# Kernel optimization log

Hardware: AMD Instinct MI355X
Metric: run time of the kernel (lower is better)

## Reference

```python
"""Hybrid bidirectional encoder trunk, two layers, applied with shared weights to two request batches.

Inputs: x_prompt (BATCH, SEQ, D_MODEL), x_sample (DEC_BATCH, DEC_SEQ, D_MODEL), plus per-layer weights.
Outputs: (y_prompt (BATCH, SEQ, D_MODEL), y_sample (DEC_BATCH, DEC_SEQ, D_MODEL)).
Even layers: one combined input projection split into bidirectional gated linear attention (GLA, chunked,
low-rank decay gates, 4 heads) and FNet Fourier mixing (4 channel groups), concatenated into one output projection.
Odd layers: grouped-query softmax attention with QK RMS-norm and 2-D axial rotary positions, 128-query blocks.
Every layer is followed by a SwiGLU FFN; all sub-layers are pre-RMSNorm residual.
"""
import jax, jax.numpy as jnp
from jax import lax
import numpy as np

D_MODEL = 1024
BATCH = 8
SEQ = 4096
DEPTH = 2
DEC_BATCH = 8
DEC_SEQ = 2048

GRID_W = 64
NORM_EPS = 1e-6
GLA_HEADS = 4
GLA_DK = 64
GLA_DV = 128
GLA_RANK = 16
GLA_GATE_NORM = 16.0
GLA_CHUNK = 64
FNET_GROUPS = 4
FNET_GW = 128
ATTN_HEADS = 8
KV_HEADS = 2
HEAD_DIM = 128
ROPE_THETA = 10000.0
Q_BLOCK = 128
FFN_HIDDEN = -(-8 * D_MODEL // (3 * 256)) * 256
AB_IN = 2 * GLA_HEADS * GLA_DK + 2 * GLA_HEADS * GLA_DV + 2 * GLA_RANK + FNET_GROUPS * FNET_GW
AB_OUT = GLA_HEADS * GLA_DV + FNET_GROUPS * FNET_GW
C_IN = (ATTN_HEADS + 2 * KV_HEADS) * HEAD_DIM


def rms_norm(x, gain):
    xf = x.astype(jnp.float32)
    y = xf * lax.rsqrt(jnp.mean(xf * xf, axis=-1, keepdims=True) + NORM_EPS)
    return (y * gain.astype(jnp.float32)).astype(x.dtype)


def gla_direction(q, k, v, g):
    b_, s_, h_, dk = q.shape
    dv = v.shape[-1]
    n = s_ // GLA_CHUNK
    qc = q.reshape(b_, n, GLA_CHUNK, h_, dk)
    kc = k.reshape(b_, n, GLA_CHUNK, h_, dk)
    vc = v.reshape(b_, n, GLA_CHUNK, h_, dv)
    gc = g.reshape(b_, n, GLA_CHUNK, h_, dk)
    bcum = jnp.cumsum(gc, axis=2)
    q_in = qc * jnp.exp(bcum)
    k_in = kc * jnp.exp(-bcum)
    lower = jnp.tril(jnp.ones((GLA_CHUNK, GLA_CHUNK), dtype=bool))
    att = jnp.where(lower, jnp.einsum('bnihd,bnjhd->bnhij', q_in, k_in), 0.0)
    o_intra = jnp.einsum('bnhij,bnjhe->bnihe', att, vc)
    b_last = bcum[:, :, -1]
    d_state = jnp.einsum('bnjhd,bnjhe->bnhde', kc * jnp.exp(b_last[:, :, None] - bcum), vc)

    def step(state, inp):
        ds, dec = inp
        return dec[..., None] * state + ds, state

    init = jnp.zeros((b_, h_, dk, dv), jnp.float32)
    _, s_prev = lax.scan(step, init, (jnp.moveaxis(d_state, 1, 0), jnp.moveaxis(jnp.exp(b_last), 1, 0)))
    s_prev = jnp.moveaxis(s_prev, 0, 1)
    o_inter = jnp.einsum('bnihd,bnhde->bnihe', q_in, s_prev)
    return (o_intra + o_inter).reshape(b_, s_, h_, dv)


def ab_mixer(x, norm_g, w_in, up_f, bias_f, up_b, bias_b, out_g, w_out):
    b_, s_, _ = x.shape
    f32 = jnp.float32
    h = rms_norm(x, norm_g)
    sizes = [GLA_HEADS * GLA_DK, GLA_HEADS * GLA_DK, GLA_HEADS * GLA_DV, GLA_HEADS * GLA_DV, GLA_RANK, GLA_RANK]
    cuts = [int(c) for c in np.cumsum(sizes)]
    q, k, v, r, lf, lb, f = jnp.split(h @ w_in, cuts, axis=-1)
    q = q.astype(f32).reshape(b_, s_, GLA_HEADS, GLA_DK) * (GLA_DK ** -0.5)
    k = k.astype(f32).reshape(b_, s_, GLA_HEADS, GLA_DK)
    v = v.astype(f32).reshape(b_, s_, GLA_HEADS, GLA_DV)
    g_f = (jax.nn.log_sigmoid(lf.astype(f32) @ up_f.astype(f32) + bias_f.astype(f32)) / GLA_GATE_NORM).reshape(b_, s_, GLA_HEADS, GLA_DK)
    g_b = (jax.nn.log_sigmoid(lb.astype(f32) @ up_b.astype(f32) + bias_b.astype(f32)) / GLA_GATE_NORM).reshape(b_, s_, GLA_HEADS, GLA_DK)
    o_f = gla_direction(q, k, v, g_f)
    o_b = jnp.flip(gla_direction(jnp.flip(q, 1), jnp.flip(k, 1), jnp.flip(v, 1), jnp.flip(g_b, 1)), 1)
    o = rms_norm(o_f + o_b, out_g).reshape(b_, s_, GLA_HEADS * GLA_DV) * jax.nn.silu(r.astype(f32))
    fg = f.astype(f32).reshape(b_, s_, FNET_GROUPS, FNET_GW)
    fo = jnp.real(jnp.fft.fft2(fg, axes=(1, 3), norm='ortho')).reshape(b_, s_, FNET_GROUPS * FNET_GW)
    mixed = jnp.concatenate([o, fo], axis=-1).astype(x.dtype) @ w_out
    return x + mixed


def axial_angles(s_):
    rows = s_ // GRID_W
    row_idx = jnp.repeat(jnp.arange(rows), GRID_W).astype(jnp.float32)
    col_idx = jnp.tile(jnp.arange(GRID_W), rows).astype(jnp.float32)
    half = HEAD_DIM // 2
    inv = ROPE_THETA ** (-jnp.arange(0, half, 2, dtype=jnp.float32) / half)
    return row_idx[:, None] * inv[None, :], col_idx[:, None] * inv[None, :]


def rope_rotate(x, ang):
    m = ang.shape[-1]
    x1, x2 = x[..., :m], x[..., m:]
    c = jnp.cos(ang)[:, None, :]
    s = jnp.sin(ang)[:, None, :]
    return jnp.concatenate([x1 * c - x2 * s, x2 * c + x1 * s], axis=-1)


def apply_axial_rope(x, ang_row, ang_col):
    half = HEAD_DIM // 2
    xf = x.astype(jnp.float32)
    out = jnp.concatenate([rope_rotate(xf[..., :half], ang_row), rope_rotate(xf[..., half:], ang_col)], axis=-1)
    return out.astype(x.dtype)


def c_mixer(x, norm_g, w_in, qn_g, kn_g, w_out):
    b_, s_, _ = x.shape
    h = rms_norm(x, norm_g)
    q, k, v = jnp.split(h @ w_in, [ATTN_HEADS * HEAD_DIM, (ATTN_HEADS + KV_HEADS) * HEAD_DIM], axis=-1)
    q = rms_norm(q.reshape(b_, s_, ATTN_HEADS, HEAD_DIM), qn_g)
    k = rms_norm(k.reshape(b_, s_, KV_HEADS, HEAD_DIM), kn_g)
    v = v.reshape(b_, s_, KV_HEADS, HEAD_DIM)
    ang_row, ang_col = axial_angles(s_)
    q = apply_axial_rope(q, ang_row, ang_col)
    k = apply_axial_rope(k, ang_row, ang_col)
    group = ATTN_HEADS // KV_HEADS
    nblk = s_ // Q_BLOCK
    qb = jnp.moveaxis(q.reshape(b_, nblk, Q_BLOCK, KV_HEADS, group, HEAD_DIM), 1, 0)
    scale = HEAD_DIM ** -0.5

    def block(qblk):
        sc = jnp.einsum('bqkgd,bskd->bkgqs', qblk, k).astype(jnp.float32) * scale
        pr = jax.nn.softmax(sc, axis=-1).astype(v.dtype)
        return jnp.einsum('bkgqs,bskd->bqkgd', pr, v)

    o = lax.map(block, qb)
    o = jnp.moveaxis(o, 0, 1).reshape(b_, s_, ATTN_HEADS * HEAD_DIM)
    return x + o @ w_out


def swiglu_ffn(x, norm_g, w_gate, w_up, w_down):
    h = rms_norm(x, norm_g)
    return x + (jax.nn.silu(h @ w_gate) * (h @ w_up)) @ w_down


def trunk(x, ab_norm, ab_w_in, gla_up_f, gla_bias_f, gla_up_b, gla_bias_b, gla_out_norm, ab_w_out,
          c_norm, c_w_in, c_q_norm, c_k_norm, c_w_out, ffn_norm, ffn_w_gate, ffn_w_up, ffn_w_down):
    for i in range(DEPTH):
        j = i // 2
        if i % 2 == 0:
            x = ab_mixer(x, ab_norm[j], ab_w_in[j], gla_up_f[j], gla_bias_f[j], gla_up_b[j], gla_bias_b[j],
                         gla_out_norm[j], ab_w_out[j])
        else:
            x = c_mixer(x, c_norm[j], c_w_in[j], c_q_norm[j], c_k_norm[j], c_w_out[j])
        x = swiglu_ffn(x, ffn_norm[i], ffn_w_gate[i], ffn_w_up[i], ffn_w_down[i])
    return x


def setup_inputs(seed: int = 0) -> dict:
    key = jax.random.key(seed)
    ks = jax.random.split(key, 24)
    ne = (DEPTH + 1) // 2
    no = DEPTH // 2
    f32 = jnp.float32

    def nrm(k, shape, scale):
        return jax.random.normal(k, shape, f32) * scale

    def gain(k, shape):
        return 1.0 + 0.01 * jax.random.normal(k, shape, f32)

    return {
        'x_prompt': nrm(ks[0], (BATCH, SEQ, D_MODEL), 1.0),
        'x_sample': nrm(ks[1], (DEC_BATCH, DEC_SEQ, D_MODEL), 1.0),
        'ab_norm': gain(ks[2], (ne, D_MODEL)),
        'ab_w_in': nrm(ks[3], (ne, D_MODEL, AB_IN), D_MODEL ** -0.5),
        'gla_up_f': nrm(ks[4], (ne, GLA_RANK, GLA_HEADS * GLA_DK), GLA_RANK ** -0.5),
        'gla_bias_f': nrm(ks[5], (ne, GLA_HEADS * GLA_DK), 0.1),
        'gla_up_b': nrm(ks[6], (ne, GLA_RANK, GLA_HEADS * GLA_DK), GLA_RANK ** -0.5),
        'gla_bias_b': nrm(ks[7], (ne, GLA_HEADS * GLA_DK), 0.1),
        'gla_out_norm': gain(ks[8], (ne, GLA_DV)),
        'ab_w_out': nrm(ks[9], (ne, AB_OUT, D_MODEL), AB_OUT ** -0.5),
        'c_norm': gain(ks[10], (no, D_MODEL)),
        'c_w_in': nrm(ks[11], (no, D_MODEL, C_IN), D_MODEL ** -0.5),
        'c_q_norm': gain(ks[12], (no, HEAD_DIM)),
        'c_k_norm': gain(ks[13], (no, HEAD_DIM)),
        'c_w_out': nrm(ks[14], (no, ATTN_HEADS * HEAD_DIM, D_MODEL), (ATTN_HEADS * HEAD_DIM) ** -0.5),
        'ffn_norm': gain(ks[15], (DEPTH, D_MODEL)),
        'ffn_w_gate': nrm(ks[16], (DEPTH, D_MODEL, FFN_HIDDEN), D_MODEL ** -0.5),
        'ffn_w_up': nrm(ks[17], (DEPTH, D_MODEL, FFN_HIDDEN), D_MODEL ** -0.5),
        'ffn_w_down': nrm(ks[18], (DEPTH, FFN_HIDDEN, D_MODEL), FFN_HIDDEN ** -0.5),
    }


def reference(x_prompt, x_sample, ab_norm, ab_w_in, gla_up_f, gla_bias_f, gla_up_b, gla_bias_b, gla_out_norm,
              ab_w_out, c_norm, c_w_in, c_q_norm, c_k_norm, c_w_out, ffn_norm, ffn_w_gate, ffn_w_up, ffn_w_down):
    y_prompt = trunk(x_prompt, ab_norm, ab_w_in, gla_up_f, gla_bias_f, gla_up_b, gla_bias_b, gla_out_norm, ab_w_out,
                     c_norm, c_w_in, c_q_norm, c_k_norm, c_w_out, ffn_norm, ffn_w_gate, ffn_w_up, ffn_w_down)
    y_sample = trunk(x_sample, ab_norm, ab_w_in, gla_up_f, gla_bias_f, gla_up_b, gla_bias_b, gla_out_norm, ab_w_out,
                     c_norm, c_w_in, c_q_norm, c_k_norm, c_w_out, ffn_norm, ffn_w_gate, ffn_w_up, ffn_w_down)
    return (y_prompt, y_sample)
```

## Files before the change

### kernel.hip

```cpp
#include <hip/hip_runtime.h>
#include <hip/hip_cooperative_groups.h>
#include <cstdio>
#include <cstdint>
namespace cg = cooperative_groups;
#define DEVI __device__ __forceinline__
namespace pg8 {
#define PG8_LAS __attribute__((address_space(3)))
typedef unsigned short bf16_t;
typedef short bf16x8 __attribute__((ext_vector_type(8)));
typedef float f32x4 __attribute__((ext_vector_type(4)));
typedef unsigned u32x4 __attribute__((ext_vector_type(4)));
constexpr int BM = 256, BK = 64, HALF = 128, HTB = HALF * BK * 2  , STAGE_BYTES = 8 * HTB, NXCD = 8, WGM = 8;

__host__ __device__ __forceinline__ int lds_byte(int r, int c) { const int st = (r >> 4) * 2 + (c >> 5), rr = r & 15, cc = c & 31, ob = rr * 64 + cc * 2; return st * 1024 + (ob ^ (((ob >> 9) & 1) << 5)); }
__host__ __device__ __forceinline__ void stage_rc(int b, int& R, int& C) { const int st = b / 1024, sb = b % 1024, swz = sb ^ (((sb >> 9) & 1) << 5); R = (st >> 1) * 16 + swz / 64; C = (st & 1) * 32 + (swz % 64) / 2; }
__host__ __device__ __forceinline__ int perm32(int rho) { const int n = rho >> 4, i = rho & 15; return 8 * (i >> 2) + 4 * n + (i & 3); }

struct Unit { int pm, pn; };
struct Gemm { const bf16_t* A; const bf16_t* Bt; int M, N, K; };

struct StaticOrder {
    int nM, nN, nwg, G, c;
    __host__ __device__ void init(int M, int N, int G_, int c_) { nM = M / BM; nN = N / BM; nwg = nM * nN; G = G_; c = c_; }
    __host__ __device__ bool next(int i, Unit& u) const {
// ... 190 lines not shown
    DEVI void a_ready(const pg8::Unit&) const {}
    DEVI void done(const pg8::Unit&) const {} };
struct FoldOrder { int G, c;
    DEVI bool next(int i, pg8::Unit& u) const { const int L = i * G + c; if (L >= 384) return false; u.pm = L & 3; u.pn = (L >> 2) + (u.pm >> 1) * 96; return true; }
    DEVI void a_ready(const pg8::Unit&) const {}
    DEVI void done(const pg8::Unit&) const {} };
enum { EM_AB1, EM_AB1T, EM_FNETP, EM_FNETS, EM_RESIN, EM_RES, EM_GLU, EM_QKV };
template <int MODE, bool NEXT = false> struct Epi {
    static constexpr bool PERM = true, AFTER_DRAIN = false;
    bf16_t* O0; bf16_t* O1; bf16_t* O2; float* F0; const float* X0; const float* X1; const float* B0; const float* B1;
    const float* SQI; float* SQO; bf16_t* XBN; const float* GN;
    DEVI float rstd_of(int row) const { return rsqrtf(SQI[row] * (1.f / 1024.f) + EPS); }
    DEVI void operator()(const f32x4 (&acc)[2][2][4][2], const pg8::Unit& u, int wr, int wc, int fr, int fq) const {
        const int rbase = u.pm * 256 + wr * 64 + fr, cb = wc * 32 + 8 * fq;
        f32x4 ga[2][2];
        if constexpr (NEXT) {
#pragma unroll
            for (int bj = 0; bj < 2; ++bj) { ga[bj][0] = *(const f32x4*)(GN + u.pn * 256 + bj * 128 + cb); ga[bj][1] = *(const f32x4*)(GN + u.pn * 256 + bj * 128 + cb + 4); } }
        float rsv[2][4];
        if constexpr (MODE == EM_AB1 || MODE == EM_GLU || MODE == EM_QKV) {
#pragma unroll
            for (int ai = 0; ai < 2; ++ai)
#pragma unroll
                for (int m = 0; m < 4; ++m) rsv[ai][m] = SQI[rbase + ai * 128 + m * 16];
#pragma unroll
            for (int ai = 0; ai < 2; ++ai)
#pragma unroll
                for (int m = 0; m < 4; ++m) rsv[ai][m] = rsqrtf(rsv[ai][m] * (1.f / 1024.f) + EPS);
        }
#pragma unroll
        for (int ai = 0; ai < 2; ++ai)
#pragma unroll
            for (int m = 0; m < 4; ++m) {
                const int row = rbase + ai * 128 + m * 16;
                float rs = 1.f, ssq = 0.f;
                if constexpr (MODE == EM_AB1 || MODE == EM_GLU || MODE == EM_QKV) rs = rsv[ai][m];
                if constexpr (MODE == EM_GLU) {
                    const f32x4 g0 = acc[ai][0][m][0] * rs, g1 = acc[ai][0][m][1] * rs, u0 = acc[ai][1][m][0] * rs, u1 = acc[ai][1][m][1] * rs;
                    f32x4 a, b;
#pragma unroll
                    for (int j = 0; j < 4; ++j) { a[j] = silu(g0[j]) * u0[j]; b[j] = silu(g1[j]) * u1[j]; }
                    *(u32x4*)(O0 + (size_t)row * FFH + u.pn * 128 + cb) = pk8(a, b);
                } else {
#pragma unroll
                    for (int bj = 0; bj < 2; ++bj) {
                        f32x4 v0 = acc[ai][bj][m][0] * rs, v1 = acc[ai][bj][m][1] * rs;
                        const int c = bj * 128 + cb;
                        if constexpr (MODE == EM_AB1) {
                            if (u.pn < 6) { *(u32x4*)(O0 + (size_t)row * 1536 + u.pn * 256 + c) = pk8(v0, v1); }
                            else { const int dir = u.pn - 6; const float* bias = dir ? B1 : B0;
                                const f32x4 b0 = *(const f32x4*)(bias + c), b1 = *(const f32x4*)(bias + c + 4);
                                f32x4 a, b;
#pragma unroll
                                for (int j = 0; j < 4; ++j) { a[j] = logsig(v0[j] + b0[j]) * 0.0625f; b[j] = logsig(v1[j] + b1[j]) * 0.0625f; }
                                float* gp = F0 + (size_t)row * 512 + dir * 256 + c; *(f32x4*)gp = a; *(f32x4*)(gp + 4) = b; }
                        } else if constexpr (MODE == EM_AB1T) {
                            const int cc = row, part = cc >> 9, t0 = (u.pn - 96 * part) * 256;
                            bf16_t* dst;
                            if (t0 < TFP) { const int b = t0 >> 11, s = (t0 & 2047) + c; dst = O0 + (size_t)part * (4096 * 2048) + (size_t)(b * 512 + (cc & 511)) * 2048 + s; }
                            else { const int tt = t0 - TFP, b = tt >> 10, s = (tt & 1023) + c; dst = O1 + (size_t)part * (4096 * 1024) + (size_t)(b * 512 + (cc & 511)) * 1024 + s; }
                            *(u32x4*)dst = pk8(v0, v1);
                        } else if constexpr (MODE == EM_FNETP) {
                            *(u32x4*)(O0 + ((size_t)(u.pn >> 1) * 2048 + row) * 512 + (u.pn & 1) * 256 + c) = pk8(v0, v1);
                        } else if constexpr (MODE == EM_FNETS) {
                            *(u32x4*)(O0 + ((size_t)(u.pn >> 1) * 1024 + row) * 512 + (u.pn & 1) * 256 + c) = pk8(v0, v1);
                        } else if constexpr (MODE == EM_RESIN) {
                            const float* xp = (row < TP ? X0 + (size_t)row * 1024 : X1 + (size_t)(row - TP) * 1024) + u.pn * 256 + c;
                            float* op = F0 + (size_t)row * 1024 + u.pn * 256 + c;
                            const f32x4 x0 = *(const f32x4*)xp + v0, x1 = *(const f32x4*)(xp + 4) + v1;
                            *(f32x4*)op = x0; *(f32x4*)(op + 4) = x1;
                            if constexpr (NEXT) { ssq += (x0[0] * x0[0] + x0[1] * x0[1]) + (x0[2] * x0[2] + x0[3] * x0[3]) + (x1[0] * x1[0] + x1[1] * x1[1]) + (x1[2] * x1[2] + x1[3] * x1[3]);
                                *(u32x4*)(XBN + (size_t)row * 1024 + u.pn * 256 + c) = pk8(x0 * ga[bj][0], x1 * ga[bj][1]); }
                        } else if constexpr (MODE == EM_RES) {
                            float* op = F0 + (size_t)row * 1024 + u.pn * 256 + c;
                            const f32x4 x0 = *(const f32x4*)op + v0, x1 = *(const f32x4*)(op + 4) + v1;
                            *(f32x4*)op = x0; *(f32x4*)(op + 4) = x1;
                            if constexpr (NEXT) { ssq += (x0[0] * x0[0] + x0[1] * x0[1]) + (x0[2] * x0[2] + x0[3] * x0[3]) + (x1[0] * x1[0] + x1[1] * x1[1]) + (x1[2] * x1[2] + x1[3] * x1[3]);
                                *(u32x4*)(XBN + (size_t)row * 1024 + u.pn * 256 + c) = pk8(x0 * ga[bj][0], x1 * ga[bj][1]); }
                        } else if constexpr (MODE == EM_QKV) {
                            bf16_t* dst;
                            if (u.pn < 4) dst = O0 + (size_t)row * 1024 + u.pn * 256 + c;
                            else if (u.pn == 4) dst = O1 + (size_t)row * 256 + c;
                            else dst = O2 + (size_t)row * 256 + c;
                            *(u32x4*)dst = pk8(v0, v1);
                        }
                    }
                    if constexpr (NEXT) { ssq += __shfl_xor(ssq, 16); ssq += __shfl_xor(ssq, 32); if (fq == 0) atomicAdd(SQO + row, ssq); }
                }
            }
    }
};

DEVI void p_fold(const float* win, const float* upf, const float* upb, bf16_t* WFT, bf16_t* WG, float* tab, int gw, int NGW, int lane) {
    if (threadIdx.x < 128) tab[threadIdx.x] = cospif((float)threadIdx.x * (1.f / 64.f));
    __syncthreads();
    for (int it = gw; it < 1024 * 16; it += NGW) {
        const int k = it >> 4, cb = it & 15, cc = cb * 64 + lane, part = cc >> 9, g = (cc >> 7) & 3, l = cc & 127;
        const float* wr = win + (size_t)k * 2080 + 1568 + g * 128;
        const int sh = part ? 96 : 0;
        float acc = 0.f;
#pragma unroll 8
        for (int w = 0; w < 128; ++w) acc += wr[w] * tab[(w * l + sh) & 127];
// ... 101 lines not shown
DEVI void p_norm(const float* src0, const float* src1, const float* gain, bf16_t* H, float* SQ, int gw, int NGW, int lane) {
    f32x4 gv[4];
#pragma unroll
    for (int j = 0; j < 4; ++j) gv[j] = *((const f32x4*)gain + lane + 64 * j);
    for (int m = gw; m < TT; m += NGW) {
        const f32x4* xr = (const f32x4*)(m < TP ? src0 + (size_t)m * DM : src1 + (size_t)(m - TP) * DM) + lane;
        f32x4 v[4]; float s = 0.f;
#pragma unroll
        for (int j = 0; j < 4; ++j) { v[j] = xr[64 * j]; s += (v[j].x * v[j].x + v[j].y * v[j].y) + (v[j].z * v[j].z + v[j].w * v[j].w); }
        const float rstd = 1.f; { const float tot = wave_sum(s); if (lane == 0) SQ[m] = tot; }
        u32x2* o8 = (u32x2*)(H + (size_t)m * DM) + lane;
#pragma unroll
        for (int j = 0; j < 4; ++j) { u32x2 w; w.x = pk2(v[j].x * rstd * gv[j].x, v[j].y * rstd * gv[j].y); w.y = pk2(v[j].z * rstd * gv[j].z, v[j].w * rstd * gv[j].w); o8[64 * j] = w; }
    }
}
DEVI void tr_item(const float* W, int ld, int col0, bf16_t* WT, int Kd, int drow0, float scale, float* scr, int k0, int n0, int lane) {
#pragma unroll 8
    for (int i = 0; i < 32; ++i) { const int kk = 2 * i + (lane >> 5); scr[kk * 33 + (lane & 31)] = W[(size_t)(k0 + kk) * ld + col0 + n0 + (lane & 31)]; }
    asm volatile("s_waitcnt lgkmcnt(0)" ::: "memory");
    const int c = lane & 7;
#pragma unroll
    for (int j = 0; j < 4; ++j) { const int n = (lane >> 3) + 8 * j; const float* s = scr + (8 * c) * 33 + n;
        u32x4 o; o.x = pk2(s[0] * scale, s[33] * scale); o.y = pk2(s[66] * scale, s[99] * scale); o.z = pk2(s[132] * scale, s[165] * scale); o.w = pk2(s[198] * scale, s[231] * scale);
        *(u32x4*)(WT + (size_t)(drow0 + n) * Kd + k0 + 8 * c) = o; }
    asm volatile("s_waitcnt lgkmcnt(0)" ::: "memory");
}
template <int MAP> DEVI bool tr_mat(int& r, const float* W, int ld, int col0, int K, int ncols, bf16_t* WT, int drow, float scale, float* scr, int lane) {
    const int nblk = ncols >> 5, cnt = (K >> 6) * nblk;
    if (r >= cnt) { r -= cnt; return false; }
    const int kb = r / nblk, nb = r - kb * nblk, n0 = nb * 32;
    int d0 = drow + n0;
    if (MAP == 1) d0 = (n0 >> 7) * 256 + (n0 & 127);
    if (MAP == 2) d0 = (n0 >> 7) * 256 + 128 + (n0 & 127);
    tr_item(W, ld, col0, WT, K, d0, scale, scr, kb * 64, n0, lane);
    return true;
}

constexpr int GP = 144;
constexpr int L_QF = 0, L_QB = 9216, L_KF = 18432, L_KB = 27648, L_VT = 36864, L_ATF = 55296, L_ATB = 64512, L_SPF = 73728, L_SPB = 92160, L_SEG = 110592;
constexpr int L_KDF = 0, L_KDB = 9216;
DEVI int crow(int r, int hi) { return (r & 3) + 8 * (r >> 2) + 4 * hi; }
DEVI bf16x8 ldf(const unsigned char* base, int row, int ks, int hi) { return *(const bf16x8*)(base + row * GP + ks * 32 + hi * 16); }

#define LBAR() do { asm volatile("s_waitcnt lgkmcnt(0)" ::: "memory"); __builtin_amdgcn_s_barrier(); asm volatile("" ::: "memory"); } while (0)
struct GlaLd { float gf[8], gb[8]; bf16_t qh[8], kh[8], vh[16]; };
template <bool FULL> DEVI void gla_load(GlaLd& L, int item, const bf16_t* QKVR, const float* G, const bf16_t* DST, int tid) {
    const int n = item >> 2, h = item & 3, tok0 = n * 64, d = tid & 63, sg = tid >> 6, e = tid & 127, s4 = tid >> 7;
#pragma unroll
    for (int i = 0; i < 8; ++i) { const float* p = G + (size_t)(tok0 + 8 * sg + i) * 512 + h * 64 + d; L.gf[i] = p[0]; L.gb[i] = p[256]; }
#pragma unroll
    for (int i = 0; i < 8; ++i) { const bf16_t* tr = QKVR + (size_t)(tok0 + 8 * sg + i) * 1536 + h * 64 + d; if (FULL) L.qh[i] = tr[0]; L.kh[i] = tr[256]; }
#pragma unroll
    for (int i = 0; i < 16; ++i) L.vh[i] = QKVR[(size_t)(tok0 + 16 * s4 + i) * 1536 + 512 + h * 128 + e];
}
DEVI void gla_prefix(const GlaLd& L, float* SEG, int tid, float (&bF)[8], float (&bB)[8], float& totF, float& totB) {
    const int d = tid & 63, sg = tid >> 6;
    bF[0] = L.gf[0];
#pragma unroll
    for (int i = 1; i < 8; ++i) bF[i] = bF[i - 1] + L.gf[i];
    bB[7] = L.gb[7];
#pragma unroll
    for (int i = 6; i >= 0; --i) bB[i] = bB[i + 1] + L.gb[i];
    SEG[sg * 64 + d] = bF[7]; SEG[512 + sg * 64 + d] = bB[0];
    LBAR();
    float offF = 0.f, offB = 0.f; totF = 0.f; totB = 0.f;
#pragma unroll
    for (int s = 0; s < 8; ++s) { const float a = SEG[s * 64 + d], b = SEG[512 + s * 64 + d]; totF += a; totB += b; if (s < sg) offF += a; if (s > sg) offB += b; }
#pragma unroll
// ... 47 lines not shown
        for (int u = 0; u < 8; ++u) { const int n = dir ? nch - 1 - (st0 + u) : st0 + u; const size_t item = (size_t)((n0 + n) * 4 + h) * 2 + dir;
            u32x4 w = {pk2(S[0], S[1]), pk2(S[2], S[3]), pk2(S[4], S[5]), pk2(S[6], S[7])};
            *(u32x4*)(DST + item * 8192 + e * 64 + d0) = w;
            S[0] = dc0[u][0] * S[0] + __uint_as_float(ds[u][0] << 16); S[1] = dc0[u][1] * S[1] + __uint_as_float(ds[u][0] & 0xffff0000u);
            S[2] = dc0[u][2] * S[2] + __uint_as_float(ds[u][1] << 16); S[3] = dc0[u][3] * S[3] + __uint_as_float(ds[u][1] & 0xffff0000u);
            S[4] = dc1[u][0] * S[4] + __uint_as_float(ds[u][2] << 16); S[5] = dc1[u][1] * S[5] + __uint_as_float(ds[u][2] & 0xffff0000u);
            S[6] = dc1[u][2] * S[6] + __uint_as_float(ds[u][3] << 16); S[7] = dc1[u][3] * S[7] + __uint_as_float(ds[u][3] & 0xffff0000u); }
    }
}
DEVI void gla_c_item(const GlaLd& L, int item, const bf16_t* QKVR, const bf16_t* DST, const float* outg, bf16_t* MIX, unsigned char* lds, int tid, int wave, int lane) {
    const int n = item >> 2, h = item & 3, tok0 = n * 64, d = tid & 63, sg = tid >> 6, r32 = lane & 31, hi = lane >> 5;
    u32x4 sp[4], rg0, rg1;
#pragma unroll
    for (int p = 0; p < 2; ++p) { const int row = (tid >> 3) + 64 * p, c = tid & 7;
        sp[2 * p] = *(const u32x4*)(DST + (size_t)(item * 2) * 8192 + row * 64 + c * 8); sp[2 * p + 1] = *(const u32x4*)(DST + (size_t)(item * 2 + 1) * 8192 + row * 64 + c * 8); }
    { const bf16_t* rp = QKVR + (size_t)(tok0 + (tid >> 3)) * 1536 + 1024 + h * 128 + 16 * (tid & 7); rg0 = *(const u32x4*)rp; rg1 = *(const u32x4*)(rp + 8); }
    float bF[8], bB[8], totF, totB;
    gla_prefix(L, (float*)(lds + L_SEG), tid, bF, bB, totF, totB);
    bf16_t* QF = (bf16_t*)(lds + L_QF); bf16_t* QB = (bf16_t*)(lds + L_QB); bf16_t* KF = (bf16_t*)(lds + L_KF); bf16_t* KB = (bf16_t*)(lds + L_KB);
#pragma unroll
    for (int i = 0; i < 8; ++i) { const float qv = bf2f(L.qh[i]), kv = bf2f(L.kh[i]);
        const int o = (8 * sg + i) * (GP / 2) + d;
        QF[o] = f2bf(qv * __expf(bF[i])); KF[o] = f2bf(kv * __expf(-bF[i])); QB[o] = f2bf(qv * __expf(bB[i])); KB[o] = f2bf(kv * __expf(-bB[i])); }
    gla_stage_vt(L, lds + L_VT, tid);
#pragma unroll
    for (int p = 0; p < 2; ++p) { const int row = (tid >> 3) + 64 * p, c = tid & 7;
        *(u32x4*)(lds + L_SPF + row * GP + c * 16) = sp[2 * p]; *(u32x4*)(lds + L_SPB + row * GP + c * 16) = sp[2 * p + 1]; }
    LBAR();
    { const int dir = wave >> 2, it = (wave >> 1) & 1, jt = wave & 1;
      const unsigned char* Qd = lds + (dir ? L_QB : L_QF); const unsigned char* Kd = lds + (dir ? L_KB : L_KF);
      f32x16 c = {};
// ... 318 lines not shown
    (void)lane; (void)gw; (void)NGW; (void)gt; (void)NGT; (void)out; (void)H; (void)bx; (void)G;
#define GRID_SYNC_CG() cg::this_grid().sync()
#define GRID_SYNC() do { CArgsP ap_ = (CArgsP)__builtin_amdgcn_kernarg_segment_ptr(); asm volatile("" : "+s"(ap_)); \
    XcdBarrier b_; b_.bar = (unsigned*)(ap_->ws + WS_CTL) + CW_BAR; b_.x = xb_xcc_id(); b_.st = (volatile LAS3 unsigned*)(lds3 + MISC_OFF); xcd_barrier(b_); } while (0)

#define SSQP(k) ((float*)(ws + WS_SSQ) + (size_t)(k) * TT)
template <int LAYER> DEVI void ffn_block(LAS3 unsigned char* lds3) {
    { PHASE_VARS
      for (int rep_ = 0; rep_ < (PROBE_GLU ? 2 : 1); ++rep_) if (PH(18)) { pg8::Gemm g{(const bf16_t*)(ws + WS_XBA), (const bf16_t*)(ws + (LAYER ? WS_W_GU1 : WS_W_GU0)), TT, 2 * FFH, 1024}; pg8::StaticOrder S; S.init(TT, 2 * FFH, G, bx);
        Epi<EM_GLU> E{(bf16_t*)(ws + WS_ACT), nullptr, nullptr, nullptr, nullptr, nullptr, nullptr, nullptr, SSQP(LAYER ? 3 : 1), nullptr, nullptr, nullptr};
        pg8::gemm_phase<Epi<EM_GLU>, pg8::StaticOrder, true, true>(lds3, g, S, E); } }
    GRID_SYNC();
    { PHASE_VARS
      if (PH(19)) { pg8::Gemm g{(const bf16_t*)(ws + WS_ACT), (const bf16_t*)(ws + (LAYER ? WS_W_D1 : WS_W_D0)), TT, 1024, FFH}; pg8::StaticOrder S; S.init(TT, 1024, G, bx);
        if constexpr (LAYER == 0) {
            Epi<EM_RES, true> E{nullptr, nullptr, nullptr, out, nullptr, nullptr, nullptr, nullptr, nullptr, SSQP(2), (bf16_t*)(ws + WS_XBB), ap->in[10]};
            pg8::gemm_phase<Epi<EM_RES, true>, pg8::StaticOrder, true, true>(lds3, g, S, E);
        } else {
            Epi<EM_RES> E{nullptr, nullptr, nullptr, out, nullptr, nullptr, nullptr, nullptr, nullptr, nullptr, nullptr, nullptr};
            pg8::gemm_phase<Epi<EM_RES>, pg8::StaticOrder, true, true>(lds3, g, S, E); } } }
}

__global__ void __launch_bounds__(512, 2) mega_fwd(Args a_unused) {
    extern __shared__ __attribute__((aligned(16))) unsigned char lds[];
    LAS3 unsigned char* lds3 = (LAS3 unsigned char*)lds;
    { if (threadIdx.x < 32) ((LAS3 unsigned*)(lds3 + MISC_OFF))[threadIdx.x] = 0u;
      __syncthreads();
      CArgsP ap0 = (CArgsP)__builtin_amdgcn_kernarg_segment_ptr();
      (void)xcd_barrier_post((unsigned*)(ap0->ws + WS_CTL) + CW_BAR, (volatile LAS3 unsigned*)(lds3 + MISC_OFF)); }
    { PHASE_VARS
      REP(0) if (PH(0)) p_fold(ap->in[3], ap->in[4], ap->in[6], (bf16_t*)(ws + WS_W_FT), (bf16_t*)(ws + WS_W_AB1) + (size_t)1536 * 1024, (float*)lds, gw, NGW, lane);
      REP(0) if (PH(1)) { p_dft((bf16_t*)(ws + WS_C4), (bf16_t*)(ws + WS_S4), 4096, 12, gt, NGT); p_dft((bf16_t*)(ws + WS_C2), (bf16_t*)(ws + WS_S2), 2048, 11, gt, NGT); }
      if (gt < 2048) { const int idx = gt >> 5, i = gt & 31; const float inv = powf(10000.f, -(float)(2 * i) * (1.f / 64.f)); const float ang = (float)idx * inv;
          ((float2*)(ws + WS_ROPE))[gt] = make_float2((float)cos((double)ang), (float)sin((double)ang)); }
      for (int i = gt; i < 3 * TT; i += NGT) SSQP(1)[i] = 0.f;
      REP(0) if (PH(2)) p_prep_fold(ap->in[0], ap->in[1], ap->in[2], (bf16_t*)(ws + WS_XBB), SSQP(0), (bf16_t*)((unsigned char*)out + OUT_HS), (bf16_t*)((unsigned char*)out + OUT_HD), (bf16_t*)(ws + WS_HM), gw, NGW, lane); }
    __syncthreads();
    { PHASE_VARS
      REP(3) if (PH(3)) { float* scr = (float*)(lds + wave * 16384);
      const float* win = ap->in[3];
      for (int it = gw; it < 11008; it += NGW) { int r = it;
          if (tr_mat<0>(r, win, 2080, 0, 1024, 256, (bf16_t*)(ws + WS_W_AB1), 0, 0.125f, scr, lane)) continue;
          if (tr_mat<0>(r, win, 2080, 256, 1024, 1280, (bf16_t*)(ws + WS_W_AB1), 256, 1.f, scr, lane)) continue;
          if (tr_mat<0>(r, ap->in[9], 1024, 0, 1024, 1024, (bf16_t*)(ws + WS_W_ABO), 0, 1.f, scr, lane)) continue;
          if (tr_mat<1>(r, ap->in[16], FFH, 0, 1024, FFH, (bf16_t*)(ws + WS_W_GU0), 0, 1.f, scr, lane)) continue;
          if (tr_mat<2>(r, ap->in[17], FFH, 0, 1024, FFH, (bf16_t*)(ws + WS_W_GU0), 0, 1.f, scr, lane)) continue;
          if (tr_mat<0>(r, ap->in[18], 1024, 0, FFH, 1024, (bf16_t*)(ws + WS_W_D0), 0, 1.f, scr, lane)) continue;
          if (tr_mat<0>(r, ap->in[11], 1536, 0, 1024, 1536, (bf16_t*)(ws + WS_W_QKV), 0, 1.f, scr, lane)) continue;
          if (tr_mat<0>(r, ap->in[14], 1024, 0, 1024, 1024, (bf16_t*)(ws + WS_W_CO), 0, 1.f, scr, lane)) continue;
          if (tr_mat<1>(r, ap->in[16] + (size_t)1024 * FFH, FFH, 0, 1024, FFH, (bf16_t*)(ws + WS_W_GU1), 0, 1.f, scr, lane)) continue;
          if (tr_mat<2>(r, ap->in[17] + (size_t)1024 * FFH, FFH, 0, 1024, FFH, (bf16_t*)(ws + WS_W_GU1), 0, 1.f, scr, lane)) continue;
          if (tr_mat<0>(r, ap->in[18] + (size_t)1024 * FFH, 1024, 0, FFH, 1024, (bf16_t*)(ws + WS_W_D1), 0, 1.f, scr, lane)) continue;
      } } }
    GRID_SYNC_CG();
    { PHASE_VARS
      REP(4) if (PH(4)) { pg8::Gemm g{(const bf16_t*)(ws + WS_XBB), (const bf16_t*)(ws + WS_W_AB1), TT, 2048, 1024}; RotOrder S; S.S.init(TT, 2048, G, bx);
        Epi<EM_AB1> E{(bf16_t*)(ws + WS_QKVR), nullptr, nullptr, (float*)(ws + WS_G), nullptr, nullptr, ap->in[5], ap->in[7], SSQP(0), nullptr, nullptr, nullptr};
        pg8::gemm_phase<Epi<EM_AB1>, RotOrder, true, true>(lds3, g, S, E); } }
    { PHASE_VARS
      REP(5) if (PH(5)) { pg8::Gemm g{(const bf16_t*)(ws + WS_W_FT), (const bf16_t*)((unsigned char*)out + OUT_HS), 1024, 2 * TF, 1024}; FoldOrder S{G, (bx + G / 2) % G};
        Epi<EM_AB1T> E{(bf16_t*)((unsigned char*)out + OUT_YTPC), (bf16_t*)((unsigned char*)out + OUT_YTSC), nullptr, nullptr, nullptr, nullptr, nullptr, nullptr, nullptr, nullptr, nullptr, nullptr};
        pg8::gemm_phase<Epi<EM_AB1T>, FoldOrder, true, true>(lds3, g, S, E); } }
    GRID_SYNC();
    { PHASE_VARS
      REP(6) if (PH(6)) { pg8::Gemm g{(const bf16_t*)(ws + WS_C4), (const bf16_t*)((unsigned char*)out + OUT_YTPC), 2048, 4096, 2048}; pg8::StaticOrder S; S.init(2048, 4096, G, bx);
        Epi<EM_FNETP> E{(bf16_t*)(ws + WS_PCP), nullptr, nullptr, nullptr, nullptr, nullptr, nullptr, nullptr, nullptr, nullptr, nullptr, nullptr};
// ... 24 lines not shown
      if (PH(9)) for (int g2 = gt; g2 < 131072; g2 += NGT) p_scan((bf16_t*)((unsigned char*)out + OUT_DST), (const float*)(ws + WS_DEC), g2);
      p_fcombine((const bf16_t*)(ws + WS_PCP), (const bf16_t*)(ws + WS_PSP), (const float*)(ws + WS_YMID), H, 0, 4096, 11, gt, NGT);
      p_fcombine((const bf16_t*)(ws + WS_PCS), (const bf16_t*)(ws + WS_PSS), (const float*)(ws + WS_YMID) + 8 * 512, H, TP, 2048, 10, gt, NGT);
      p_fmid((const bf16_t*)((unsigned char*)out + OUT_YTPC), (const float*)(ws + WS_YMID), H, 0, 4096, gw, NGW, lane);
      p_fmid((const bf16_t*)((unsigned char*)out + OUT_YTSC), (const float*)(ws + WS_YMID) + 8 * 512, H, TP, 2048, gw, NGW, lane); }
    GRID_SYNC();
    { PHASE_VARS
      REP(10) if (PH(10)) { const bf16_t* QKVR = (const bf16_t*)(ws + WS_QKVR); const float* Gb = (const float*)(ws + WS_G); const bf16_t* DST = (const bf16_t*)((unsigned char*)out + OUT_DST);
        GlaLd A; gla_load<true>(A, bx, QKVR, Gb, DST, tid);
        for (int item = bx; item < 3072; item += G) { GlaLd B; const int nx = item + G < 3072 ? item + G : item;
            gla_load<true>(B, nx, QKVR, Gb, DST, tid);
            gla_c_item(A, item, QKVR, DST, ap->in[8], H, lds, tid, wave, lane); A = B; } } }
    GRID_SYNC();
    { PHASE_VARS
      if (PH(11)) { pg8::Gemm g{H, (const bf16_t*)(ws + WS_W_ABO), TT, 1024, 1024}; pg8::StaticOrder S; S.init(TT, 1024, G, bx);
        Epi<EM_RESIN, true> E{nullptr, nullptr, nullptr, out, ap->in[0], ap->in[1], nullptr, nullptr, nullptr, SSQP(1), (bf16_t*)(ws + WS_XBA), ap->in[15]};
        pg8::gemm_phase<Epi<EM_RESIN, true>, pg8::StaticOrder, true, true>(lds3, g, S, E); } }
    GRID_SYNC();
    ffn_block<0>(lds3);
    GRID_SYNC();
    { PHASE_VARS
      if (PH(13)) { pg8::Gemm g{(const bf16_t*)(ws + WS_XBB), (const bf16_t*)(ws + WS_W_QKV), TT, 1536, 1024}; pg8::StaticOrder S; S.init(TT, 1536, G, bx);
        Epi<EM_QKV> E{(bf16_t*)(ws + WS_Q), (bf16_t*)(ws + WS_K), (bf16_t*)(ws + WS_V), nullptr, nullptr, nullptr, nullptr, nullptr, SSQP(2), nullptr, nullptr, nullptr};
        pg8::gemm_phase<Epi<EM_QKV>, pg8::StaticOrder, true, true>(lds3, g, S, E); } }
    GRID_SYNC();
    { PHASE_VARS
      if (PH(14)) p_qkrope((bf16_t*)(ws + WS_Q), (bf16_t*)(ws + WS_K), ap->in[12], ap->in[13], (const float2*)(ws + WS_ROPE), gw, NGW, lane); }
    GRID_SYNC();
    { PHASE_VARS
      if (PH(15)) { const int vx = bx & 7, vi = bx >> 3;
        bf16_t* Qb = (bf16_t*)(ws + WS_Q); bf16_t* Kb = (bf16_t*)(ws + WS_K); bf16_t* Vb = (bf16_t*)(ws + WS_V); bf16_t* AO = (bf16_t*)(ws + WS_AO);
        for (int i6 = 0; i6 < (PROBE_ATTN ? 12 : 6); ++i6) { const int i = i6 % 6;
            int b, kvh, hq, qb, row0, seq;
            if (i < 4) { const int combo = vx * 2 + (i >> 1), u = (i & 1) * 32 + vi; b = combo >> 1; kvh = combo & 1; hq = kvh * 4 + (u >> 4); qb = u & 15; row0 = b * 4096; seq = 4096; }
            else { const int combo = vx * 2 + (i - 4), u = vi; b = combo >> 1; kvh = combo & 1; hq = kvh * 4 + (u >> 3); qb = u & 7; row0 = TP + b * 2048; seq = 2048; }
            attn::attn_dense_body<attn::bf16>(Qb + (size_t)(row0 + qb * 256) * 1024 + hq * 128, Kb + (size_t)row0 * 256 + kvh * 128, Vb + (size_t)row0 * 256 + kvh * 128,
                                              AO + (size_t)(row0 + qb * 256) * 1024 + hq * 128, seq, (char*)lds);
            __syncthreads();
        } } }
    GRID_SYNC();
    { PHASE_VARS
      if (PH(16)) { pg8::Gemm g{(const bf16_t*)(ws + WS_AO), (const bf16_t*)(ws + WS_W_CO), TT, 1024, 1024}; pg8::StaticOrder S; S.init(TT, 1024, G, bx);
        Epi<EM_RES, true> E{nullptr, nullptr, nullptr, out, nullptr, nullptr, nullptr, nullptr, nullptr, SSQP(3), (bf16_t*)(ws + WS_XBA), ap->in[15] + 1024};
        pg8::gemm_phase<Epi<EM_RES, true>, pg8::StaticOrder, true, true>(lds3, g, S, E); } }
    GRID_SYNC();
    ffn_block<1>(lds3);
}

extern "C" void kernel_launch(void* const* d_in, const int* in_sizes, int n_in, void* d_out, int out_size, void* d_ws, size_t ws_size, hipStream_t stream) {
    static int grid = 0;
    if (grid == 0) {
        int dev = 0, cus = 0, per_cu = 0;
        if (n_in != 19 || out_size != TT * DM || ws_size < WS_END) { fprintf(stderr, "kernel_launch: unexpected shapes: n_in %d out %d ws %zu (need %zu)\n", n_in, out_size, ws_size, (size_t)WS_END); grid = -1; return; }
        if (hipGetDevice(&dev) != hipSuccess || hipDeviceGetAttribute(&cus, hipDeviceAttributeMultiprocessorCount, dev) != hipSuccess) { fprintf(stderr, "kernel_launch: device query failed\n"); grid = -1; return; }
        if (hipFuncSetAttribute((const void*)mega_fwd, hipFuncAttributeMaxDynamicSharedMemorySize, LDS_BYTES) != hipSuccess) { fprintf(stderr, "kernel_launch: hipFuncSetAttribute failed\n"); grid = -1; return; }
        if (hipOccupancyMaxActiveBlocksPerMultiprocessor(&per_cu, (const void*)mega_fwd, 512, LDS_BYTES) != hipSuccess || per_cu < 1) fprintf(stderr, "kernel_launch: occupancy query reports %d blocks per CU\n", per_cu);
        (void)hipGetLastError();
        if (cus != 256) { fprintf(stderr, "kernel_launch: built for a 256-CU device, found %d\n", cus); grid = -1; return; }
// ... 12 lines not shown
```

Before: 3.818 ms.

## Keep residual stream in bf16 and fold RMSNorm gains into transposed weights

The residual stream now lives in a single bf16 buffer (XBA) instead of an fp32 copy plus a separately gain-scaled bf16 copy. The next sub-layer's RMSNorm gain is folded into the gate/up and QKV weights during the one-time weight transpose, so the epilogue writes unscaled x. The AB1 projection output is split into separate planar q/k and v/r buffers, and the gate bias load is hoisted out of the row loop. This cuts residual read/write traffic in every residual epilogue, but accumulating the residual in bf16 loses precision compared with the fp32 reference.

```diff
diff --git a/kernel.hip b/kernel.hip
--- a/kernel.hip
+++ b/kernel.hip
@@ -228,9 +228,9 @@
     DEVI void operator()(const f32x4 (&acc)[2][2][4][2], const pg8::Unit& u, int wr, int wc, int fr, int fq) const {
         const int rbase = u.pm * 256 + wr * 64 + fr, cb = wc * 32 + 8 * fq;
         f32x4 ga[2][2];
-        if constexpr (NEXT) {
-#pragma unroll
-            for (int bj = 0; bj < 2; ++bj) { ga[bj][0] = *(const f32x4*)(GN + u.pn * 256 + bj * 128 + cb); ga[bj][1] = *(const f32x4*)(GN + u.pn * 256 + bj * 128 + cb + 4); } }
+        if constexpr (MODE == EM_AB1) { if (u.pn >= 6) { const float* bias = (u.pn - 6) ? B1 : B0;
+#pragma unroll
+            for (int bj = 0; bj < 2; ++bj) { ga[bj][0] = *(const f32x4*)(bias + bj * 128 + cb); ga[bj][1] = *(const f32x4*)(bias + bj * 128 + cb + 4); } } }
         float rsv[2][4];
         if constexpr (MODE == EM_AB1 || MODE == EM_GLU || MODE == EM_QKV) {
 #pragma unroll
@@ -261,9 +261,10 @@
                         f32x4 v0 = acc[ai][bj][m][0] * rs, v1 = acc[ai][bj][m][1] * rs;
                         const int c = bj * 128 + cb;
                         if constexpr (MODE == EM_AB1) {
-                            if (u.pn < 6) { *(u32x4*)(O0 + (size_t)row * 1536 + u.pn * 256 + c) = pk8(v0, v1); }
-                            else { const int dir = u.pn - 6; const float* bias = dir ? B1 : B0;
-                                const f32x4 b0 = *(const f32x4*)(bias + c), b1 = *(const f32x4*)(bias + c + 4);
+                            if (u.pn < 2) { *(u32x4*)(O0 + (size_t)u.pn * ((size_t)TT * 256) + (size_t)row * 256 + c) = pk8(v0, v1); }
+                            else if (u.pn < 6) { *(u32x4*)(O0 + (size_t)(u.pn >> 1) * ((size_t)TT * 512) + (size_t)row * 512 + (u.pn & 1) * 256 + c) = pk8(v0, v1); }
+                            else { const int dir = u.pn - 6;
+                                const f32x4 b0 = ga[bj][0], b1 = ga[bj][1];
                                 f32x4 a, b;
 #pragma unroll
                                 for (int j = 0; j < 4; ++j) { a[j] = logsig(v0[j] + b0[j]) * 0.0625f; b[j] = logsig(v1[j] + b1[j]) * 0.0625f; }
@@ -280,17 +281,18 @@
                             *(u32x4*)(O0 + ((size_t)(u.pn >> 1) * 1024 + row) * 512 + (u.pn & 1) * 256 + c) = pk8(v0, v1);
                         } else if constexpr (MODE == EM_RESIN) {
                             const float* xp = (row < TP ? X0 + (size_t)row * 1024 : X1 + (size_t)(row - TP) * 1024) + u.pn * 256 + c;
-                            float* op = F0 + (size_t)row * 1024 + u.pn * 256 + c;
                             const f32x4 x0 = *(const f32x4*)xp + v0, x1 = *(const f32x4*)(xp + 4) + v1;
-                            *(f32x4*)op = x0; *(f32x4*)(op + 4) = x1;
+                            ssq += (x0[0] * x0[0] + x0[1] * x0[1]) + (x0[2] * x0[2] + x0[3] * x0[3]) + (x1[0] * x1[0] + x1[1] * x1[1]) + (x1[2] * x1[2] + x1[3] * x1[3]);
+                            *(u32x4*)(XBN + (size_t)row * 1024 + u.pn * 256 + c) = pk8(x0, x1);
+                        } else if constexpr (MODE == EM_RES) {
+                            bf16_t* rp = XBN + (size_t)row * 1024 + u.pn * 256 + c;
+                            const u32x4 w = *(const u32x4*)rp;
+                            f32x4 x0 = {__uint_as_float(w[0] << 16), __uint_as_float(w[0] & 0xffff0000u), __uint_as_float(w[1] << 16), __uint_as_float(w[1] & 0xffff0000u)};
+                            f32x4 x1 = {__uint_as_float(w[2] << 16), __uint_as_float(w[2] & 0xffff0000u), __uint_as_float(w[3] << 16), __uint_as_float(w[3] & 0xffff0000u)};
+                            x0 = x0 + v0; x1 = x1 + v1;
                             if constexpr (NEXT) { ssq += (x0[0] * x0[0] + x0[1] * x0[1]) + (x0[2] * x0[2] + x0[3] * x0[3]) + (x1[0] * x1[0] + x1[1] * x1[1]) + (x1[2] * x1[2] + x1[3] * x1[3]);
-                                *(u32x4*)(XBN + (size_t)row * 1024 + u.pn * 256 + c) = pk8(x0 * ga[bj][0], x1 * ga[bj][1]); }
-                        } else if constexpr (MODE == EM_RES) {
-                            float* op = F0 + (size_t)row * 1024 + u.pn * 256 + c;
-                            const f32x4 x0 = *(const f32x4*)op + v0, x1 = *(const f32x4*)(op + 4) + v1;
-                            *(f32x4*)op = x0; *(f32x4*)(op + 4) = x1;
-                            if constexpr (NEXT) { ssq += (x0[0] * x0[0] + x0[1] * x0[1]) + (x0[2] * x0[2] + x0[3] * x0[3]) + (x1[0] * x1[0] + x1[1] * x1[1]) + (x1[2] * x1[2] + x1[3] * x1[3]);
-                                *(u32x4*)(XBN + (size_t)row * 1024 + u.pn * 256 + c) = pk8(x0 * ga[bj][0], x1 * ga[bj][1]); }
+                                *(u32x4*)rp = pk8(x0, x1); }
+                            else { float* op = F0 + (size_t)row * 1024 + u.pn * 256 + c; *(f32x4*)op = x0; *(f32x4*)(op + 4) = x1; }
                         } else if constexpr (MODE == EM_QKV) {
                             bf16_t* dst;
                             if (u.pn < 4) dst = O0 + (size_t)row * 1024 + u.pn * 256 + c;
@@ -299,7 +301,7 @@
                             *(u32x4*)dst = pk8(v0, v1);
                         }
                     }
-                    if constexpr (NEXT) { ssq += __shfl_xor(ssq, 16); ssq += __shfl_xor(ssq, 32); if (fq == 0) atomicAdd(SQO + row, ssq); }
+                    if constexpr (MODE == EM_RESIN || (MODE == EM_RES && NEXT)) { ssq += __shfl_xor(ssq, 16); ssq += __shfl_xor(ssq, 32); if (fq == 0) atomicAdd(SQO + row, ssq); }
                 }
             }
     }
@@ -431,9 +433,9 @@
         for (int j = 0; j < 4; ++j) { u32x2 w; w.x = pk2(v[j].x * rstd * gv[j].x, v[j].y * rstd * gv[j].y); w.y = pk2(v[j].z * rstd * gv[j].z, v[j].w * rstd * gv[j].w); o8[64 * j] = w; }
     }
 }
-DEVI void tr_item(const float* W, int ld, int col0, bf16_t* WT, int Kd, int drow0, float scale, float* scr, int k0, int n0, int lane) {
+DEVI void tr_item(const float* W, int ld, int col0, bf16_t* WT, int Kd, int drow0, float scale, const float* kg, float* scr, int k0, int n0, int lane) {
 #pragma unroll 8
-    for (int i = 0; i < 32; ++i) { const int kk = 2 * i + (lane >> 5); scr[kk * 33 + (lane & 31)] = W[(size_t)(k0 + kk) * ld + col0 + n0 + (lane & 31)]; }
+    for (int i = 0; i < 32; ++i) { const int kk = 2 * i + (lane >> 5); scr[kk * 33 + (lane & 31)] = W[(size_t)(k0 + kk) * ld + col0 + n0 + (lane & 31)] * (kg ? kg[k0 + kk] : 1.f); }
     asm volatile("s_waitcnt lgkmcnt(0)" ::: "memory");
     const int c = lane & 7;
 #pragma unroll
@@ -442,14 +444,14 @@
         *(u32x4*)(WT + (size_t)(drow0 + n) * Kd + k0 + 8 * c) = o; }
     asm volatile("s_waitcnt lgkmcnt(0)" ::: "memory");
 }
-template <int MAP> DEVI bool tr_mat(int& r, const float* W, int ld, int col0, int K, int ncols, bf16_t* WT, int drow, float scale, float* scr, int lane) {
+template <int MAP> DEVI bool tr_mat(int& r, const float* W, int ld, int col0, int K, int ncols, bf16_t* WT, int drow, float scale, float* scr, int lane, const float* kg = nullptr) {
     const int nblk = ncols >> 5, cnt = (K >> 6) * nblk;
     if (r >= cnt) { r -= cnt; return false; }
     const int kb = r / nblk, nb = r - kb * nblk, n0 = nb * 32;
     int d0 = drow + n0;
     if (MAP == 1) d0 = (n0 >> 7) * 256 + (n0 & 127);
     if (MAP == 2) d0 = (n0 >> 7) * 256 + 128 + (n0 & 127);
-    tr_item(W, ld, col0, WT, K, d0, scale, scr, kb * 64, n0, lane);
+    tr_item(W, ld, col0, WT, K, d0, scale, kg, scr, kb * 64, n0, lane);
     return true;
 }
 
@@ -466,9 +468,9 @@
 #pragma unroll
     for (int i = 0; i < 8; ++i) { const float* p = G + (size_t)(tok0 + 8 * sg + i) * 512 + h * 64 + d; L.gf[i] = p[0]; L.gb[i] = p[256]; }
 #pragma unroll
-    for (int i = 0; i < 8; ++i) { const bf16_t* tr = QKVR + (size_t)(tok0 + 8 * sg + i) * 1536 + h * 64 + d; if (FULL) L.qh[i] = tr[0]; L.kh[i] = tr[256]; }
-#pragma unroll
-    for (int i = 0; i < 16; ++i) L.vh[i] = QKVR[(size_t)(tok0 + 16 * s4 + i) * 1536 + 512 + h * 128 + e];
+    for (int i = 0; i < 8; ++i) { const bf16_t* tr = QKVR + (size_t)(tok0 + 8 * sg + i) * 256 + h * 64 + d; if (FULL) L.qh[i] = tr[0]; L.kh[i] = tr[(size_t)TT * 256]; }
+#pragma unroll
+    for (int i = 0; i < 16; ++i) L.vh[i] = QKVR[(size_t)TT * 512 + (size_t)(tok0 + 16 * s4 + i) * 512 + h * 128 + e];
 }
 DEVI void gla_prefix(const GlaLd& L, float* SEG, int tid, float (&bF)[8], float (&bB)[8], float& totF, float& totB) {
     const int d = tid & 63, sg = tid >> 6;
@@ -546,7 +548,7 @@
 #pragma unroll
     for (int p = 0; p < 2; ++p) { const int row = (tid >> 3) + 64 * p, c = tid & 7;
         sp[2 * p] = *(const u32x4*)(DST + (size_t)(item * 2) * 8192 + row * 64 + c * 8); sp[2 * p + 1] = *(const u32x4*)(DST + (size_t)(item * 2 + 1) * 8192 + row * 64 + c * 8); }
-    { const bf16_t* rp = QKVR + (size_t)(tok0 + (tid >> 3)) * 1536 + 1024 + h * 128 + 16 * (tid & 7); rg0 = *(const u32x4*)rp; rg1 = *(const u32x4*)(rp + 8); }
+    { const bf16_t* rp = QKVR + (size_t)TT * 1024 + (size_t)(tok0 + (tid >> 3)) * 512 + h * 128 + 16 * (tid & 7); rg0 = *(const u32x4*)rp; rg1 = *(const u32x4*)(rp + 8); }
     float bF[8], bB[8], totF, totB;
     gla_prefix(L, (float*)(lds + L_SEG), tid, bF, bB, totF, totB);
     bf16_t* QF = (bf16_t*)(lds + L_QF); bf16_t* QB = (bf16_t*)(lds + L_QB); bf16_t* KF = (bf16_t*)(lds + L_KF); bf16_t* KB = (bf16_t*)(lds + L_KB);
@@ -895,10 +897,10 @@
     { PHASE_VARS
       if (PH(19)) { pg8::Gemm g{(const bf16_t*)(ws + WS_ACT), (const bf16_t*)(ws + (LAYER ? WS_W_D1 : WS_W_D0)), TT, 1024, FFH}; pg8::StaticOrder S; S.init(TT, 1024, G, bx);
         if constexpr (LAYER == 0) {
-            Epi<EM_RES, true> E{nullptr, nullptr, nullptr, out, nullptr, nullptr, nullptr, nullptr, nullptr, SSQP(2), (bf16_t*)(ws + WS_XBB), ap->in[10]};
+            Epi<EM_RES, true> E{nullptr, nullptr, nullptr, nullptr, nullptr, nullptr, nullptr, nullptr, nullptr, SSQP(2), (bf16_t*)(ws + WS_XBA), nullptr};
             pg8::gemm_phase<Epi<EM_RES, true>, pg8::StaticOrder, true, true>(lds3, g, S, E);
         } else {
-            Epi<EM_RES> E{nullptr, nullptr, nullptr, out, nullptr, nullptr, nullptr, nullptr, nullptr, nullptr, nullptr, nullptr};
+            Epi<EM_RES> E{nullptr, nullptr, nullptr, out, nullptr, nullptr, nullptr, nullptr, nullptr, nullptr, (bf16_t*)(ws + WS_XBA), nullptr};
             pg8::gemm_phase<Epi<EM_RES>, pg8::StaticOrder, true, true>(lds3, g, S, E); } } }
 }
 
@@ -924,13 +926,13 @@
           if (tr_mat<0>(r, win, 2080, 0, 1024, 256, (bf16_t*)(ws + WS_W_AB1), 0, 0.125f, scr, lane)) continue;
           if (tr_mat<0>(r, win, 2080, 256, 1024, 1280, (bf16_t*)(ws + WS_W_AB1), 256, 1.f, scr, lane)) continue;
           if (tr_mat<0>(r, ap->in[9], 1024, 0, 1024, 1024, (bf16_t*)(ws + WS_W_ABO), 0, 1.f, scr, lane)) continue;
-          if (tr_mat<1>(r, ap->in[16], FFH, 0, 1024, FFH, (bf16_t*)(ws + WS_W_GU0), 0, 1.f, scr, lane)) continue;
-          if (tr_mat<2>(r, ap->in[17], FFH, 0, 1024, FFH, (bf16_t*)(ws + WS_W_GU0), 0, 1.f, scr, lane)) continue;
+          if (tr_mat<1>(r, ap->in[16], FFH, 0, 1024, FFH, (bf16_t*)(ws + WS_W_GU0), 0, 1.f, scr, lane, ap->in[15])) continue;
+          if (tr_mat<2>(r, ap->in[17], FFH, 0, 1024, FFH, (bf16_t*)(ws + WS_W_GU0), 0, 1.f, scr, lane, ap->in[15])) continue;
           if (tr_mat<0>(r, ap->in[18], 1024, 0, FFH, 1024, (bf16_t*)(ws + WS_W_D0), 0, 1.f, scr, lane)) continue;
-          if (tr_mat<0>(r, ap->in[11], 1536, 0, 1024, 1536, (bf16_t*)(ws + WS_W_QKV), 0, 1.f, scr, lane)) continue;
+          if (tr_mat<0>(r, ap->in[11], 1536, 0, 1024, 1536, (bf16_t*)(ws + WS_W_QKV), 0, 1.f, scr, lane, ap->in[10])) continue;
           if (tr_mat<0>(r, ap->in[14], 1024, 0, 1024, 1024, (bf16_t*)(ws + WS_W_CO), 0, 1.f, scr, lane)) continue;
-          if (tr_mat<1>(r, ap->in[16] + (size_t)1024 * FFH, FFH, 0, 1024, FFH, (bf16_t*)(ws + WS_W_GU1), 0, 1.f, scr, lane)) continue;
-          if (tr_mat<2>(r, ap->in[17] + (size_t)1024 * FFH, FFH, 0, 1024, FFH, (bf16_t*)(ws + WS_W_GU1), 0, 1.f, scr, lane)) continue;
+          if (tr_mat<1>(r, ap->in[16] + (size_t)1024 * FFH, FFH, 0, 1024, FFH, (bf16_t*)(ws + WS_W_GU1), 0, 1.f, scr, lane, ap->in[15] + 1024)) continue;
+          if (tr_mat<2>(r, ap->in[17] + (size_t)1024 * FFH, FFH, 0, 1024, FFH, (bf16_t*)(ws + WS_W_GU1), 0, 1.f, scr, lane, ap->in[15] + 1024)) continue;
           if (tr_mat<0>(r, ap->in[18] + (size_t)1024 * FFH, 1024, 0, FFH, 1024, (bf16_t*)(ws + WS_W_D1), 0, 1.f, scr, lane)) continue;
       } } }
     GRID_SYNC_CG();
@@ -985,13 +987,13 @@
     GRID_SYNC();
     { PHASE_VARS
       if (PH(11)) { pg8::Gemm g{H, (const bf16_t*)(ws + WS_W_ABO), TT, 1024, 1024}; pg8::StaticOrder S; S.init(TT, 1024, G, bx);
-        Epi<EM_RESIN, true> E{nullptr, nullptr, nullptr, out, ap->in[0], ap->in[1], nullptr, nullptr, nullptr, SSQP(1), (bf16_t*)(ws + WS_XBA), ap->in[15]};
+        Epi<EM_RESIN, true> E{nullptr, nullptr, nullptr, nullptr, ap->in[0], ap->in[1], nullptr, nullptr, nullptr, SSQP(1), (bf16_t*)(ws + WS_XBA), nullptr};
         pg8::gemm_phase<Epi<EM_RESIN, true>, pg8::StaticOrder, true, true>(lds3, g, S, E); } }
     GRID_SYNC();
     ffn_block<0>(lds3);
     GRID_SYNC();
     { PHASE_VARS
-      if (PH(13)) { pg8::Gemm g{(const bf16_t*)(ws + WS_XBB), (const bf16_t*)(ws + WS_W_QKV), TT, 1536, 1024}; pg8::StaticOrder S; S.init(TT, 1536, G, bx);
+      if (PH(13)) { pg8::Gemm g{(const bf16_t*)(ws + WS_XBA), (const bf16_t*)(ws + WS_W_QKV), TT, 1536, 1024}; pg8::StaticOrder S; S.init(TT, 1536, G, bx);
         Epi<EM_QKV> E{(bf16_t*)(ws + WS_Q), (bf16_t*)(ws + WS_K), (bf16_t*)(ws + WS_V), nullptr, nullptr, nullptr, nullptr, nullptr, SSQP(2), nullptr, nullptr, nullptr};
         pg8::gemm_phase<Epi<EM_QKV>, pg8::StaticOrder, true, true>(lds3, g, S, E); } }
     GRID_SYNC();
@@ -1012,7 +1014,7 @@
     GRID_SYNC();
     { PHASE_VARS
       if (PH(16)) { pg8::Gemm g{(const bf16_t*)(ws + WS_AO), (const bf16_t*)(ws + WS_W_CO), TT, 1024, 1024}; pg8::StaticOrder S; S.init(TT, 1024, G, bx);
-        Epi<EM_RES, true> E{nullptr, nullptr, nullptr, out, nullptr, nullptr, nullptr, nullptr, nullptr, SSQP(3), (bf16_t*)(ws + WS_XBA), ap->in[15] + 1024};
+        Epi<EM_RES, true> E{nullptr, nullptr, nullptr, nullptr, nullptr, nullptr, nullptr, nullptr, nullptr, SSQP(3), (bf16_t*)(ws + WS_XBA), nullptr};
         pg8::gemm_phase<Epi<EM_RES, true>, pg8::StaticOrder, true, true>(lds3, g, S, E); } }
     GRID_SYNC();
     ffn_block<1>(lds3);
```

New measurement: 3.629 ms. 4.9% less time.
